# Optimization experiments

Measured on AMD Instinct MI355X. Metric: run time of the kernel, lower is better.

## Reference

```python
import math
import jax
import jax.numpy as jnp
from jax import lax
import numpy as np

D_MODEL = 1024
BATCH = 1
SEQ = 16384
DEPTH = 2
DEC_BATCH = 16
DEC_SEQ = 2048

HEAD_DIM = 64
DN_HEADS = 4
DN_WIDTH = DN_HEADS * HEAD_DIM
DN_CHUNK = 64
CONV_WIDTH = 5
DIL_HEADS = 4
DIL_WIDTH = DIL_HEADS * HEAD_DIM
DIL_PATTERNS = ((128, 1), (512, 4), (2048, 16))
SSM_WIDTH = 256
SSM_GROUP = 16
SSM_GROUPS = SSM_WIDTH // SSM_GROUP
SSM_STATE = 64
NA_HEADS = 4
NA_WIDTH = NA_HEADS * HEAD_DIM
GRID_W = 64
NA_WIN_R = 8
NA_WIN_C = 16

MIX_WIDTH = DN_WIDTH + DIL_WIDTH + SSM_WIDTH + NA_WIDTH
IN_SIZES = (3 * DN_WIDTH, DN_WIDTH, 2 * DN_HEADS, 2 * DN_HEADS, 3 * DIL_WIDTH, SSM_WIDTH, 3 * NA_WIDTH)
IN_COLS = 3 * DN_WIDTH + DN_WIDTH + 4 * DN_HEADS + 3 * DIL_WIDTH + SSM_WIDTH + 3 * NA_WIDTH
D_FF = 4 * D_MODEL
ROPE_THETA = 10000.0
EPS = 1e-6
NEG = -1e30


def rms_norm(x, w):
    xf = x.astype(jnp.float32)
    y = xf * lax.rsqrt(jnp.mean(xf * xf, axis=-1, keepdims=True) + EPS)
    return (y * w.astype(jnp.float32)).astype(x.dtype)


def l2_normalise(t):
    return t * lax.rsqrt(jnp.sum(t * t, axis=-1, keepdims=True) + EPS)


def rotary_tables(seq):
    inv_freq = ROPE_THETA ** (-jnp.arange(0, HEAD_DIM, 2, dtype=jnp.float32) / HEAD_DIM)
    ang = jnp.arange(seq, dtype=jnp.float32)[:, None] * inv_freq[None, :]
    return jnp.cos(ang), jnp.sin(ang)


def rotary(t, cos, sin):
    t1, t2 = jnp.split(t, 2, axis=-1)
    c, s = cos[None, :, None, :], sin[None, :, None, :]
    return jnp.concatenate([t1 * c - t2 * s, t2 * c + t1 * s], axis=-1)


def split_heads3(t, heads):
    bsz, seq, _ = t.shape
    q, k, v = jnp.split(t, 3, axis=-1)
    return (q.reshape(bsz, seq, heads, HEAD_DIM), k.reshape(bsz, seq, heads, HEAD_DIM),
            v.reshape(bsz, seq, heads, HEAD_DIM))


def centred_depthwise_conv(x, w):
    ch = x.shape[-1]
    half = w.shape[0] // 2
    return lax.conv_general_dilated(x, w[:, None, :], window_strides=(1,), padding=[(half, half)],
                                    dimension_numbers=('NWC', 'WIO', 'NWC'), feature_group_count=ch)


def delta_rule_chunked(q, k, v, g, beta):
    bsz, heads, seq, hd = q.shape
    n = seq // DN_CHUNK
    q, k, v = (t.reshape(bsz, heads, n, DN_CHUNK, hd) for t in (q, k, v))
    g = g.reshape(bsz, heads, n, DN_CHUNK)
    beta = beta.reshape(bsz, heads, n, DN_CHUNK)
    gam = jnp.cumsum(g, axis=-1)
    incl = jnp.tril(jnp.ones((DN_CHUNK, DN_CHUNK), dtype=bool))
    strict = jnp.tril(jnp.ones((DN_CHUNK, DN_CHUNK), dtype=bool), -1)
    decay = jnp.exp(jnp.where(incl, gam[..., :, None] - gam[..., None, :], -jnp.inf))
    kb = k * beta[..., None]
    lower = jnp.where(strict, jnp.einsum('bhncd,bhnkd->bhnck', kb, k) * decay, 0.0)
    eye = jnp.eye(DN_CHUNK, dtype=q.dtype)
    rhs = jnp.concatenate([v * beta[..., None], kb * jnp.exp(gam)[..., None]], axis=-1)
    sol = lax.linalg.triangular_solve(eye + lower, rhs, left_side=True, lower=True, unit_diagonal=True)
    u, w = jnp.split(sol, 2, axis=-1)
    attn = jnp.einsum('bhncd,bhnkd->bhnck', q, k) * decay
    qg = q * jnp.exp(gam)[..., None]
    kd = k * jnp.exp(gam[..., -1:] - gam)[..., None]
    gl = jnp.exp(gam[..., -1])

    def step(state, xs):
        qg_i, kd_i, u_i, w_i, attn_i, gl_i = xs
        v_new = u_i - jnp.einsum('bhcd,bhde->bhce', w_i, state)
        o = jnp.einsum('bhcd,bhde->bhce', qg_i, state) + jnp.einsum('bhck,bhke->bhce', attn_i, v_new)
        state = state * gl_i[..., None, None] + jnp.einsum('bhcd,bhce->bhde', kd_i, v_new)
        return state, o

    xs = tuple(jnp.moveaxis(t, 2, 0) for t in (qg, kd, u, w, attn, gl))
    state0 = jnp.zeros((bsz, heads, hd, hd), q.dtype)
    _, o = lax.scan(step, state0, xs)
    return jnp.moveaxis(o, 0, 2).reshape(bsz, heads, seq, hd)


def deltanet_mixer(qkv, gate, a_in, b_in, conv_w, a_log, dt_bias, norm_w):
    bsz, seq, _ = qkv.shape
    qkv = jax.nn.silu(centred_depthwise_conv(qkv, conv_w.astype(jnp.float32)))
    q, k, v = split_heads3(qkv, DN_HEADS)
    q, k, v = (t.transpose(0, 2, 1, 3) for t in (q, k, v))
    q = l2_normalise(q) * HEAD_DIM ** -0.5
    k = l2_normalise(k)
    a_in = a_in.reshape(bsz, seq, 2, DN_HEADS)
    b_in = b_in.reshape(bsz, seq, 2, DN_HEADS)
    g = -jnp.exp(a_log.astype(jnp.float32)) * jax.nn.softplus(a_in + dt_bias.astype(jnp.float32))
    beta = jax.nn.sigmoid(b_in)
    g = g.transpose(2, 0, 3, 1)
    beta = beta.transpose(2, 0, 3, 1)
    flip = lambda t: jnp.flip(t, axis=2)
    o_f = delta_rule_chunked(q, k, v, g[0], beta[0])
    o_b = flip(delta_rule_chunked(flip(q), flip(k), flip(v), flip(g[1]), flip(beta[1])))
    o = (o_f + o_b).transpose(0, 2, 1, 3)
    o = rms_norm(o, norm_w) * jax.nn.silu(gate.reshape(bsz, seq, DN_HEADS, HEAD_DIM))
    return o.reshape(bsz, seq, DN_WIDTH)


def dilated_branch(q, k, v, dil, half):
    bsz, seq, heads, hd = q.shape
    length = seq // dil
    nb = -(-length // half)
    lp = nb * half

    def by_residue(t, lo, hi):
        t = t.reshape(bsz, length, dil, heads, hd).transpose(0, 2, 1, 3, 4)
        return jnp.pad(t, ((0, 0), (0, 0), (lo, hi), (0, 0), (0, 0)))

    qr = by_residue(q, 0, lp - length).reshape(bsz, dil, nb, half, heads, hd)
    kr = by_residue(k, half, lp - length + half).reshape(bsz, dil, nb + 2, half, heads, hd)
    vr = by_residue(v, half, lp - length + half).reshape(bsz, dil, nb + 2, half, heads, hd)
    band = lambda t: jnp.concatenate([t[:, :, :-2], t[:, :, 1:-1], t[:, :, 2:]], axis=3)
    kb, vb = band(kr), band(vr)
    mq = jnp.arange(nb)[:, None] * half + jnp.arange(half)[None, :]
    mk = jnp.arange(nb)[:, None] * half - half + jnp.arange(3 * half)[None, :]
    ok = ((jnp.abs(mk[:, None, :] - mq[:, :, None]) <= half)
          & (mk[:, None, :] >= 0) & (mk[:, None, :] < length))
    s = jnp.einsum('bgnqhd,bgnkhd->bgnhqk', qr, kb) * hd ** -0.5
    s = jnp.where(ok[None, None, :, None], s, NEG)
    m = jnp.max(s, axis=-1)
    p = jnp.exp(s - m[..., None])
    l = jnp.sum(p, axis=-1)
    o = jnp.einsum('bgnhqk,bgnkhd->bgnqhd', p, vb) / jnp.swapaxes(l, -1, -2)[..., None]
    o = o.reshape(bsz, dil, lp, heads, hd)[:, :, :length].transpose(0, 2, 1, 3, 4).reshape(bsz, seq, heads, hd)
    back = lambda t: jnp.swapaxes(t, -1, -2).reshape(bsz, dil, lp, heads)[:, :, :length].transpose(0, 2, 1, 3).reshape(bsz, seq, heads)
    return o, back(m), back(l)


def dilated_attention(q, k, v):
    outs, maxes, dens = [], [], []
    for window, dil in DIL_PATTERNS:
        o, m, l = dilated_branch(q, k, v, dil, window // (2 * dil))
        outs.append(o)
        maxes.append(m)
        dens.append(l)
    o, m, l = jnp.stack(outs), jnp.stack(maxes), jnp.stack(dens)
    wgt = l * jnp.exp(m - jnp.max(m, axis=0, keepdims=True))
    return jnp.sum(wgt[..., None] * o, axis=0) / jnp.sum(wgt, axis=0)[..., None]


def complex_affine_combine(e1, e2):
    a1r, a1i, b1r, b1i = e1
    a2r, a2i, b2r, b2i = e2
    return (a2r * a1r - a2i * a1i, a2r * a1i + a2i * a1r,
            a2r * b1r - a2i * b1i + b2r, a2r * b1i + a2i * b1r + b2i)


def s5_direction(u, lam_re, lam_im, log_dt, b_re, b_im, c_re, c_im, reverse):
    seq = u.shape[1]
    dt = jnp.exp(log_dt)[:, None]
    mag = jnp.exp(lam_re * dt)
    ar, ai = mag * jnp.cos(lam_im * dt), mag * jnp.sin(lam_im * dt)
    den = lam_re * lam_re + lam_im * lam_im
    fr = ((ar - 1.0) * lam_re + ai * lam_im) / den
    fi = (ai * lam_re - (ar - 1.0) * lam_im) / den
    bbr = fr[..., None] * b_re - fi[..., None] * b_im
    bbi = fr[..., None] * b_im + fi[..., None] * b_re
    xr = jnp.einsum('bsgp,gnp->bsgn', u, bbr)
    xi = jnp.einsum('bsgp,gnp->bsgn', u, bbi)
    shape = (1, seq) + ar.shape
    elems = (jnp.broadcast_to(ar, shape), jnp.broadcast_to(ai, shape), xr, xi)
    _, _, hr, hi = lax.associative_scan(complex_affine_combine, elems, reverse=reverse, axis=1)
    return jnp.einsum('bsgn,gpn->bsgp', hr, c_re) - jnp.einsum('bsgn,gpn->bsgp', hi, c_im)


def s5_mixer(u, lam_re, lam_im, log_dt, b_re, b_im, c_re, c_im, d_skip, glu_w, glu_b):
    bsz, seq, _ = u.shape
    f = lambda t: t.astype(jnp.float32)
    ug = u.reshape(bsz, seq, SSM_GROUPS, SSM_GROUP)
    y = (s5_direction(ug, f(lam_re[0]), f(lam_im[0]), f(log_dt[0]), f(b_re[0]), f(b_im[0]), f(c_re[0]), f(c_im[0]), False)
         + s5_direction(ug, f(lam_re[1]), f(lam_im[1]), f(log_dt[1]), f(b_re[1]), f(b_im[1]), f(c_re[1]), f(c_im[1]), True))
    y = y.reshape(bsz, seq, SSM_WIDTH) + f(d_skip) * u
    z = jax.nn.gelu(y)
    return z * jax.nn.sigmoid(z @ f(glu_w) + f(glu_b))


def neighbourhood_attention(q, k, v, rpb):
    bsz, seq, heads, hd = q.shape
    rows = seq // GRID_W
    wr = min(NA_WIN_R, rows)
    grid = lambda t: t.reshape(bsz, rows, GRID_W, heads, hd)
    qg, kg, vg = grid(q), grid(k), grid(v)
    r = jnp.arange(rows)
    ridx = jnp.clip(r - wr // 2, 0, rows - wr)[:, None] + jnp.arange(wr)[None, :]
# ... rest of the reference not shown
```

## Files before the change

kernel.hip:

```cpp
#include <hip/hip_runtime.h>
#include <hip/hip_cooperative_groups.h>
#include <cstdio>
namespace cg = cooperative_groups;

#ifndef MULTI_LAUNCH
#define MULTI_LAUNCH 0
#endif

typedef unsigned short bf16_t;
typedef __attribute__((ext_vector_type(8))) short bf16x8;
typedef __attribute__((ext_vector_type(4))) float f32x4;

constexpr size_t T = 49152;
constexpr int SMEM_BYTES = 72 * 1024;
constexpr int NPHASE = 18;

constexpr size_t SZ_WIN1 = 2944ull * 1024 * 2;
constexpr size_t SZ_WOUT1 = 1024ull * 1024 * 2;
constexpr size_t SZ_WFF = 4096ull * 1024 * 2;
constexpr size_t SZ_WGLU1 = 256ull * 256 * 2;
constexpr size_t OFF_WIN = 0;
constexpr size_t OFF_WOUT = OFF_WIN + 2 * SZ_WIN1;
constexpr size_t OFF_WFF1 = OFF_WOUT + 2 * SZ_WOUT1;
constexpr size_t OFF_WFF2 = OFF_WFF1 + 2 * SZ_WFF;
constexpr size_t OFF_WGLU = OFF_WFF2 + 2 * SZ_WFF;
constexpr size_t OFF_ROPE = OFF_WGLU + 2 * SZ_WGLU1;
constexpr size_t OFF_S5P = OFF_ROPE + 2ull * 16384 * 32 * 4;
constexpr size_t SZ_S5P = 2ull * 2 * 16 * 64 * 34 * 4;
constexpr size_t OFF_CTR = OFF_S5P + SZ_S5P;
constexpr size_t OFF_CARRY = OFF_CTR + 256;
constexpr size_t SZ_CARRY = 768ull * 2 * 16 * 64 * 2 * 4;
constexpr size_t OFF_ACT = OFF_CARRY + SZ_CARRY;
// ... 45 lines not shown
  return row < 16384 ? p.in[0] + row * 1024 : p.in[1] + (row - 16384) * 1024;
}

__device__ __forceinline__ int win_src_col(int n) {
  if (n < 256) return 768 + n;
  if (n < 512) return 1040 + (n - 256);
  if (n < 768) return 1808 + (n - 512);
  if (n < 1024) return 2064 + (n - 768);
  if (n < 1792) return n - 1024;
  if (n < 2304) return 1296 + (n - 1792);
  if (n < 2816) return 2320 + (n - 2304);
  if (n < 2832) return 1024 + (n - 2816);
  return -1;
}

__device__ __forceinline__ int opaque_tid() { int t = threadIdx.x; asm volatile("" : "+v"(t)); return t; }

__device__ void prep_phase(const P& p, char* smem) {
  float* sm = (float*)smem;
  const int tid = opaque_tid(), tx = tid & 31, ty = tid >> 5;
  constexpr int NT_IN = 32 * 92, NT_OUT = 32 * 32, NT_FF1 = 32 * 128, NT_FF2 = 128 * 32, NT_GLU = 8 * 8;
  constexpr int PER_L = NT_IN + NT_OUT + NT_FF1 + NT_FF2 + NT_GLU;
  for (int job = blockIdx.x; job < 2 * PER_L; job += gridDim.x) {
    int l = job / PER_L, j = job % PER_L;
    const float* src; bf16_t* dst; const float* scale = nullptr; int K, N, ntn; bool perm = false;
    if (j < NT_IN) {
      src = p.in[3] + (size_t)l * 1024 * 2832; dst = (bf16_t*)(p.ws + OFF_WIN + l * SZ_WIN1);
      K = 1024; N = 2832; ntn = 92; scale = p.in[2] + l * 1024; perm = true;
    } else if ((j -= NT_IN) < NT_OUT) {
      src = p.in[19] + (size_t)l * 1024 * 1024; dst = (bf16_t*)(p.ws + OFF_WOUT + l * SZ_WOUT1);
      K = 1024; N = 1024; ntn = 32;
    } else if ((j -= NT_OUT) < NT_FF1) {
      src = p.in[21] + (size_t)l * 1024 * 4096; dst = (bf16_t*)(p.ws + OFF_WFF1 + l * SZ_WFF);
      K = 1024; N = 4096; ntn = 128; scale = p.in[20] + l * 1024;
    } else if ((j -= NT_FF1) < NT_FF2) {
      src = p.in[22] + (size_t)l * 4096 * 1024; dst = (bf16_t*)(p.ws + OFF_WFF2 + l * SZ_WFF);
      K = 4096; N = 1024; ntn = 32;
    } else {
      j -= NT_FF2;
      src = p.in[16] + (size_t)l * 256 * 256; dst = (bf16_t*)(p.ws + OFF_WGLU + l * SZ_WGLU1);
      K = 256; N = 256; ntn = 8;
    }
    int kt = j / ntn, nt = j % ntn;
// ... 40 lines not shown
    float fi = (ai * lre - arm1 * lim) / den;
    float* o = s5p + (size_t)i * 34;
    o[0] = ar; o[1] = ai;
    for (int q = 0; q < 16; ++q) {
      float br = p.in[11][(size_t)i * 16 + q], bi = p.in[12][(size_t)i * 16 + q];
      o[2 + q] = fr * br - fi * bi;
      o[18 + q] = fr * bi + fi * br;
    }
  }
  if (blockIdx.x == 0 && tid < 64) ((int*)(p.ws + OFF_CTR))[tid] = 0;
}

template <int MODE>
__device__ void gemm_phase(const P& p, int layer, char* smem) {
  constexpr int K = (MODE == 3) ? 4096 : (MODE == 4) ? 256 : 1024;
  constexpr int NTN = (MODE == 0) ? 23 : (MODE == 1) ? 8 : (MODE == 2) ? 32 : (MODE == 3) ? 8 : 2;
  constexpr bool AF32 = (MODE == 0 || MODE == 2);
  constexpr int NK = K / 64;
  const int tid = opaque_tid(), lane = tid & 63, wid = tid >> 6, wm = wid >> 1, wn = wid & 1;
  const int lr = lane & 15, lq = lane >> 4;
  bf16_t* sA = (bf16_t*)smem;
  bf16_t* sB = (bf16_t*)(smem + 32768);
  float* sRstd = (float*)(smem + 65536);
  const bf16_t* Bt;
  if (MODE == 0) Bt = (const bf16_t*)(p.ws + OFF_WIN + layer * SZ_WIN1);
  else if (MODE == 1) Bt = (const bf16_t*)(p.ws + OFF_WOUT + layer * SZ_WOUT1);
  else if (MODE == 2) Bt = (const bf16_t*)(p.ws + OFF_WFF1 + layer * SZ_WFF);
  else if (MODE == 3) Bt = (const bf16_t*)(p.ws + OFF_WFF2 + layer * SZ_WFF);
  else Bt = (const bf16_t*)(p.ws + OFF_WGLU + layer * SZ_WGLU1);
  const bf16_t* A16 = (MODE == 1) ? (const bf16_t*)(p.ws + OFF_ZMIX)
                    : (MODE == 3) ? (const bf16_t*)(p.ws + OFF_H)
                                  : (const bf16_t*)(p.ws + OFF_ZC);
  const int c8 = tid & 7, r0 = tid >> 3;
  const int G = gridDim.x;
  int vb = blockIdx.x;
  if ((G & 7) == 0) vb = (blockIdx.x & 7) * (G >> 3) + (blockIdx.x >> 3);
  constexpr int total = 384 * NTN;

  if (vb >= total) return;
  constexpr int DIST = AF32 ? 1 : 2;
  float4 ra0a, ra0b, ra1a, ra1b, ra2a, ra2b, ra3a, ra3b;
  uint4 rhX0, rhX1, rhX2, rhX3, rbX0, rbX1, rbX2, rbX3;
  uint4 rhY0, rhY1, rhY2, rhY3, rbY0, rbY1, rbY2, rbY3;
  const float* abase = nullptr;
  const bf16_t* abase16 = nullptr;
  const bf16_t* bbase = nullptr;
  float ss[4] = {0.f, 0.f, 0.f, 0.f};
  int lt = vb, lk = 0;
  bool lvalid = true;
#define SET_PTRS(tt_) { \
    const int mt_ = (tt_) / NTN, nt_ = (tt_) % NTN; \
    const size_t rr_ = (size_t)mt_ * 128 + r0; \
    if (AF32) { \
      if (MODE == 0 && layer == 0) abase = xin_row(p, rr_) + c8 * 8; \
      else abase = p.out + rr_ * 1024 + c8 * 8; \
    } else { abase16 = A16 + rr_ * K + c8 * 8; } \
    bbase = Bt + ((size_t)nt_ * 128 + r0) * K + c8 * 8; }
#define LD_I(i, RA, RB2, RH, RB) \
    if (AF32) { RA = *(const float4*)(abase + i * 32 * 1024 + ko); RB2 = *(const float4*)(abase + i * 32 * 1024 + ko + 4); } \
    else { RH = *(const uint4*)(abase16 + (size_t)i * 32 * K + ko); } \
    RB = *(const uint4*)(bbase + (size_t)i * 32 * K + ko);
#define LOAD_STAGE(S_) { if (lvalid) { const int ko = lk * 64; \
    LD_I(0, ra0a, ra0b, rh##S_##0, rb##S_##0) LD_I(1, ra1a, ra1b, rh##S_##1, rb##S_##1) \
    LD_I(2, ra2a, ra2b, rh##S_##2, rb##S_##2) LD_I(3, ra3a, ra3b, rh##S_##3, rb##S_##3) } \
    if (++lk == NK) { lk = 0; lt += G; lvalid = lt < total; if (lvalid) SET_PTRS(lt) } }
#define ST_I(i, RA, RB2, RH, RB) { \
    int row = r0 + 32 * i; \
    int off = sbuf_ * 8192 + row * 64 + ((c8 ^ (row & 7)) * 8); \
    uint4 av; \
    if (AF32) { \
      float4 x0 = RA, x1 = RB2; \
      ss[i] += x0.x * x0.x + x0.y * x0.y + x0.z * x0.z + x0.w * x0.w + x1.x * x1.x + x1.y * x1.y + x1.z * x1.z + x1.w * x1.w; \
      av.x = pack2(x0.x, x0.y); av.y = pack2(x0.z, x0.w); av.z = pack2(x1.x, x1.y); av.w = pack2(x1.z, x1.w); \
    } else { av = RH; } \
    *(uint4*)(sA + off) = av; \
    *(uint4*)(sB + off) = RB; }
#define STORE_STAGE(S_, b_) { const int sbuf_ = (b_); \
    ST_I(0, ra0a, ra0b, rh##S_##0, rb##S_##0) ST_I(1, ra1a, ra1b, rh##S_##1, rb##S_##1) \
    ST_I(2, ra2a, ra2b, rh##S_##2, rb##S_##2) ST_I(3, ra3a, ra3b, rh##S_##3, rb##S_##3) }
#define COMPUTE_STAGE(b_) { \
    const bf16_t* cA = sA + (b_) * 8192; \
    const bf16_t* cB = sB + (b_) * 8192; \
    _Pragma("unroll") for (int kk = 0; kk < 2; ++kk) { \
      bf16x8 af[4], bfr[4]; \
      const int chunk = kk * 4 + lq; \
      _Pragma("unroll") for (int mi = 0; mi < 4; ++mi) { \
        int row = wm * 64 + mi * 16 + lr; \
        af[mi] = *(const bf16x8*)(cA + row * 64 + ((chunk ^ (row & 7)) * 8)); } \
      _Pragma("unroll") for (int ni = 0; ni < 4; ++ni) { \
        int row = wn * 64 + ni * 16 + lr; \
        bfr[ni] = *(const bf16x8*)(cB + row * 64 + ((chunk ^ (row & 7)) * 8)); } \
      _Pragma("unroll") for (int mi = 0; mi < 4; ++mi) \
        _Pragma("unroll") for (int ni = 0; ni < 4; ++ni) \
          acc[mi][ni] = __builtin_amdgcn_mfma_f32_16x16x32_bf16(af[mi], bfr[ni], acc[mi][ni], 0, 0, 0); } }
  SET_PTRS(lt)
  LOAD_STAGE(X)
  if (DIST == 2) LOAD_STAGE(Y)
  STORE_STAGE(X, 0)
  __syncthreads();
  int t = vb;
  int buf = 0;
#pragma unroll 1
  while (true) {
    const int m_tile = t / NTN, n_tile = t % NTN;
    const size_t row0 = (size_t)m_tile * 128;
    const int t_next = t + G;
    f32x4 acc[4][4];
#pragma unroll
    for (int a = 0; a < 4; ++a)
#pragma unroll
      for (int b = 0; b < 4; ++b) acc[a][b] = (f32x4){0.f, 0.f, 0.f, 0.f};
    float ssd[4] = {0.f, 0.f, 0.f, 0.f};
#pragma unroll 1
    for (int kt = 0; kt < NK; kt += (DIST == 2 ? 2 : 1)) {
      if (DIST == 2) {
        LOAD_STAGE(X)
        COMPUTE_STAGE(0)
        STORE_STAGE(Y, 1)
        __syncthreads();
        LOAD_STAGE(Y)
        COMPUTE_STAGE(1)
        STORE_STAGE(X, 0)
        __syncthreads();
      } else {
        LOAD_STAGE(X)
        COMPUTE_STAGE(buf)
        if (kt + 1 == NK) {
#pragma unroll
          for (int i = 0; i < 4; ++i) { ssd[i] = ss[i]; ss[i] = 0.f; }
        }
        STORE_STAGE(X, buf ^ 1)
        __syncthreads();
        buf ^= 1;
      }
    }
    if (AF32) {
#pragma unroll
      for (int i = 0; i < 4; ++i) {
        float s = ssd[i];
        s += __shfl_xor(s, 1); s += __shfl_xor(s, 2); s += __shfl_xor(s, 4);
        if (c8 == 0) sRstd[r0 + 32 * i] = rsqrtf(s * (1.f / 1024.f) + 1e-6f);
      }
      __syncthreads();
    }
    if (MODE == 0) {
      if (n_tile == 22) {
        if (wn == 0) {
          float* AB = (float*)(p.ws + OFF_AB);
#pragma unroll
          for (int mi = 0; mi < 4; ++mi)
#pragma unroll
            for (int j = 0; j < 4; ++j) {
              int rl = wm * 64 + mi * 16 + lq * 4 + j;
              AB[(row0 + rl) * 16 + lr] = acc[mi][0][j] * sRstd[rl];
            }
        }
      } else {
        const bool rot = (n_tile == 2 || n_tile == 3 || n_tile == 14 || n_tile == 15);
        const float scl = (n_tile == 2 || n_tile == 3 || n_tile == 6 || n_tile == 7) ? 0.125f : 1.f;
        bf16_t* dst; int ld, cbase;
        if (n_tile < 8) { dst = (bf16_t*)(p.ws + OFF_ZMIX); ld = 1024; cbase = n_tile * 128; }
        else if (n_tile < 14) { dst = (bf16_t*)(p.ws + OFF_ZDN); ld = 768; cbase = (n_tile - 8) * 128; }
        else if (n_tile < 18) { dst = (bf16_t*)(p.ws + OFF_ZDIL); ld = 512; cbase = (n_tile - 14) * 128; }
        else { dst = (bf16_t*)(p.ws + OFF_ZNA); ld = 512; cbase = (n_tile - 18) * 128; }
        const float* cosT = (const float*)(p.ws + OFF_ROPE);
        const float* sinT = cosT + 16384 * 32;
#pragma unroll
        for (int mi = 0; mi < 4; ++mi)
#pragma unroll
          for (int j = 0; j < 4; ++j) {
            int rl = wm * 64 + mi * 16 + lq * 4 + j;
            size_t grow = row0 + rl;
            float r = sRstd[rl];
            float v[4];
#pragma unroll
            for (int ni = 0; ni < 4; ++ni) v[ni] = acc[mi][ni][j] * r;
            if (rot) {
              int pos = grow < 16384 ? (int)grow : (int)((grow - 16384) & 2047);
#pragma unroll
              for (int ni = 0; ni < 2; ++ni) {
                int f = ni * 16 + lr;
                float c = cosT[pos * 32 + f], s = sinT[pos * 32 + f];
                float t1 = v[ni], t2 = v[ni + 2];
                v[ni] = t1 * c - t2 * s;
                v[ni + 2] = t2 * c + t1 * s;
              }
            }
#pragma unroll
            for (int ni = 0; ni < 4; ++ni)
              dst[grow * ld + cbase + wn * 64 + ni * 16 + lr] = f2bf(v[ni] * scl);
          }
      }
    } else {
#pragma unroll
      for (int mi = 0; mi < 4; ++mi)
#pragma unroll
        for (int j = 0; j < 4; ++j) {
          int rl = wm * 64 + mi * 16 + lq * 4 + j;
          size_t grow = row0 + rl;
#pragma unroll
          for (int ni = 0; ni < 4; ++ni) {
            int col = n_tile * 128 + wn * 64 + ni * 16 + lr;
            float a = acc[mi][ni][j];
            if (MODE == 1 || MODE == 3) {
              float* xo = p.out + grow * 1024 + col;
              float xr = (MODE == 1 && layer == 0) ? xin_row(p, grow)[col] : *xo;
              *xo = xr + a;
            } else if (MODE == 2) {
              float v = fmaxf(a * sRstd[rl], 0.f);
              ((bf16_t*)(p.ws + OFF_H))[grow * 4096 + col] = f2bf(v * v);
            } else {
              float zc = bf2f(((const bf16_t*)(p.ws + OFF_ZC))[grow * 256 + col]);
              float g = a + p.in[17][layer * 256 + col];
              ((bf16_t*)(p.ws + OFF_ZMIX))[grow * 1024 + 512 + col] = f2bf(zc * sigmoidf_(g));
            }
          }
        }
    }
    if (t_next >= total) break;
    t = t_next;
  }
#undef SET_PTRS
#undef LD_I
#undef LOAD_STAGE
#undef ST_I
#undef STORE_STAGE
#undef COMPUTE_STAGE
}

__device__ void dn_intra(const P& p, int layer, int item, char* smem) {
  const int tid = opaque_tid(), lane = tid & 63, w = tid >> 6;
  const int c = item >> 2, h = item & 3;
  const int tok0 = c * 64;
  int s0, s1; seq_bounds(tok0, s0, s1);
  float* sK = (float*)smem;
  float* sV = sK + 64 * 65;
  float* sL = sV + 64 * 64;
  float* sGam = sL + 2 * 64 * 64;
  float* sBeta = sGam + 128;
  const bf16_t* ZDN = (const bf16_t*)(p.ws + OFF_ZDN);
  bf16_t* QK = (bf16_t*)(p.ws + OFF_QK);
  float* AB = (float*)(p.ws + OFF_AB);
  {
    float cw[3][5];
#pragma unroll
    for (int part = 0; part < 3; ++part)
#pragma unroll
      for (int j = 0; j < 5; ++j)
        cw[part][j] = p.in[4][((size_t)layer * 5 + j) * 768 + part * 256 + h * 64 + lane];
#pragma unroll 1
    for (int tl = w * 16; tl < w * 16 + 16; ++tl) {
      int tok = tok0 + tl;
      float a3[3] = {0.f, 0.f, 0.f};
#pragma unroll
      for (int j = 0; j < 5; ++j) {
        int tt = tok + j - 2;
        if (tt >= s0 && tt < s1) {
          const bf16_t* rp = ZDN + (size_t)tt * 768 + h * 64 + lane;
#pragma unroll
          for (int part = 0; part < 3; ++part) a3[part] += cw[part][j] * bf2f(rp[part * 256]);
        }
      }
#pragma unroll
      for (int part = 0; part < 3; ++part) a3[part] = a3[part] * sigmoidf_(a3[part]);
      float qs = wave_sum(a3[0] * a3[0]);
      float ks = wave_sum(a3[1] * a3[1]);
      float qv = a3[0] * rsqrtf(qs + 1e-6f) * 0.125f;
      float kv = a3[1] * rsqrtf(ks + 1e-6f);
      bf16_t qb = f2bf(qv), kb = f2bf(kv);
      QK[(size_t)tok * 512 + h * 64 + lane] = qb;
      QK[(size_t)tok * 512 + 256 + h * 64 + lane] = kb;
      sK[tl * 65 + lane] = bf2f(kb);
      sV[tl * 64 + lane] = a3[2];
    }
  }
  if (w < 2) {
// ... 156 lines not shown
  }
  l = l * alpha + ls;
#pragma unroll
  for (int dt = 0; dt < 4; ++dt) { o[dt][0] *= alpha; o[dt][1] *= alpha; o[dt][2] *= alpha; o[dt][3] *= alpha; }
#pragma unroll
  for (int kt = 0; kt < NKT; ++kt) {
    const int vo = ks.vtoff(i0 + kt * 16) + quad * 4;
#pragma unroll
    for (int dt = 0; dt < 4; ++dt) {
      bf16x4 a = *(const bf16x4*)(vt + (dt * 16 + lr) * rs + vo);
      o[dt] = __builtin_amdgcn_mfma_f32_16x16x16bf16_1k(a, pb[kt], o[dt], 0, 0, 0);
    }
  }
}

__device__ __forceinline__ void stage_vt(const bf16_t* Vg, int base, int stride, int nkeys, int s0, int s1, bf16_t* vt, int rs, int tid) {
  for (int idx = tid; idx < nkeys * 8; idx += 256) {
    const int key = idx % nkeys, chunk = idx / nkeys;
    const int tk = min(max(base + stride * key, s0), s1 - 1);
    uint4 v = *(const uint4*)(Vg + (size_t)tk * 512 + chunk * 8);
    bf16_t* d = vt + (chunk * 8) * rs + key;
    d[0] = (bf16_t)(v.x & 0xffff); d[rs] = (bf16_t)(v.x >> 16);
    d[2 * rs] = (bf16_t)(v.y & 0xffff); d[3 * rs] = (bf16_t)(v.y >> 16);
    d[4 * rs] = (bf16_t)(v.z & 0xffff); d[5 * rs] = (bf16_t)(v.z >> 16);
    d[6 * rs] = (bf16_t)(v.w & 0xffff); d[7 * rs] = (bf16_t)(v.w >> 16);
  }
}

__device__ __forceinline__ void attn_store(bf16_t* dst, float l, const f32x4 (&o)[4], int quad) {
  l += __shfl_xor(l, 16);
  l += __shfl_xor(l, 32);
// ... 16 lines not shown
  bf16_t* ZMIX = (bf16_t*)(p.ws + OFF_ZMIX);
  const bf16_t* Kg = (const bf16_t*)(p.ws + OFF_ZDIL) + h * 64;
  const bf16_t* Vg = Kg + 256;
#pragma unroll 1
  for (int ci = 0; ci < 4; ++ci) {
    const int c = 4 * w + ci;
    const int tq = t0 + c + 16 * lr;
    bf16_t* qp = ZMIX + (size_t)tq * 1024 + 256 + h * 64;
    const bf16x8 q0 = *(const bf16x8*)(qp + quad * 8);
    const bf16x8 q1 = *(const bf16x8*)(qp + 32 + quad * 8);
    float m = -1e30f, l = 0.f;
    f32x4 o[4];
#pragma unroll
    for (int dt = 0; dt < 4; ++dt) o[dt] = (f32x4){0.f, 0.f, 0.f, 0.f};
    __syncthreads();
    stage_vt(Vg, t0 - 64, 1, 384, s0, s1, vt, 392, tid);
    __syncthreads();
    {
      DilKeys ks{t0 - 64, 1, tq, s0, s1, 0};
#pragma unroll 1
      for (int hb = 0; hb < 2; ++hb) attn_block<12>(q0, q1, Kg, ks, hb * 192, vt, 392, m, l, o, lr, quad);
    }
    __syncthreads();
    stage_vt(Vg, t0 - 256 + ci, 4, 192, s0, s1, vt, 200, tid);
    __syncthreads();
    {
      DilKeys ks{t0 - 256 + ci, 4, tq, s0, s1, 0};
      attn_block<12>(q0, q1, Kg, ks, 0, vt, 200, m, l, o, lr, quad);
    }
#pragma unroll 1
    for (int st = 0; st < 2; ++st) {
      __syncthreads();
#pragma unroll 1
      for (int ww = 0; ww < 4; ++ww)
        stage_vt(Vg, t0 - 1024 + 4 * ww + ci + 16 * (st * 80), 16, 80, s0, s1, vt + ww * 64 * 88, 88, tid);
      __syncthreads();
      DilKeys ks{t0 - 1024 + c, 16, tq, s0, s1, st * 80};
      attn_block<5>(q0, q1, Kg, ks, st * 80, vt + w * 64 * 88, 88, m, l, o, lr, quad);
    }
    attn_store(qp, l, o, quad);
  }
}

__device__ void na_item(const P& p, int layer, int item, char* smem) {
  const int tid = opaque_tid(), lane = tid & 63, w = tid >> 6, lr = lane & 15, quad = lane >> 4;
  const int R = item >> 2, h = item & 3;
  const int tr0 = R * 64;
  int s0, s1; seq_bounds(tr0, s0, s1);
  const int r = (tr0 - s0) >> 6, rows = (s1 - s0) >> 6;
  const int rstart = min(max(r - 4, 0), rows - 8);
  bf16_t* vt = (bf16_t*)smem;
  bf16_t* ZMIX = (bf16_t*)(p.ws + OFF_ZMIX);
  const bf16_t* Kg = (const bf16_t*)(p.ws + OFF_ZNA) + h * 64;
  const bf16_t* Vg = Kg + 256;
  const int c = 16 * w + lr;
  const int tq = tr0 + c;
  bf16_t* qp = ZMIX + (size_t)tq * 1024 + 768 + h * 64;
  const bf16x8 q0 = *(const bf16x8*)(qp + quad * 8);
  const bf16x8 q1 = *(const bf16x8*)(qp + 32 + quad * 8);
  __syncthreads();
  stage_vt(Vg, s0 + rstart * 64, 1, 512, s0, s1, vt, 520, tid);
  __syncthreads();
  const int cl = min(max(16 * w - 8, 0), 32);
  NaKeys ks{s0 + rstart * 64 + cl, cl, c, min(max(c - 8, 0), 48), rstart - r + 7, p.in[18] + (size_t)(layer * 4 + h) * 15 * 31};
  float m = -1e30f, l = 0.f;
  f32x4 o[4];
#pragma unroll
  for (int dt = 0; dt < 4; ++dt) o[dt] = (f32x4){0.f, 0.f, 0.f, 0.f};
#pragma unroll 1
  for (int hb = 0; hb < 2; ++hb) attn_block<8>(q0, q1, Kg, ks, hb * 128, vt, 520, m, l, o, lr, quad);
  attn_store(qp, l, o, quad);
}

__device__ void dn_scan(const P& p, int item, char* smem) {
  const int tid = opaque_tid(), lane = tid & 63, w = tid >> 6, lr = lane & 15, quad = lane >> 4;
  int dir, h, chunk0, nch;
// ... 24 lines not shown
    rk##slot##_1 = *(const uint4*)(KT + ((size_t)(c_ * 4 + h) * 64 + lrow + 32) * 64 + lch * 8); \
    rg##slot = AB[(tok0_ + (tid & 63)) * 16 + dir * 4 + h]; }
#define SCAN_STORE(slot, buf) { \
    char* b_ = smem + (buf) * BUF; \
    *(uint4*)(b_ + (lrow * RS + lch * 8) * 2) = rw##slot##_0; \
    *(uint4*)(b_ + ((lrow + 32) * RS + lch * 8) * 2) = rw##slot##_1; \
    *(uint4*)(b_ + 64 * RS * 2 + (lrow * RS + lch * 8) * 2) = rk##slot##_0; \
    *(uint4*)(b_ + 64 * RS * 2 + ((lrow + 32) * RS + lch * 8) * 2) = rk##slot##_1; \
    *(uint4*)(b_ + 2 * 64 * RS * 2 + (lrow * RS + lch * 8) * 2) = ru##slot##_0; \
    *(uint4*)(b_ + 2 * 64 * RS * 2 + ((lrow + 32) * RS + lch * 8) * 2) = ru##slot##_1; \
    if (tid < 64) ((float*)(b_ + 3 * 64 * RS * 2))[tid] = rg##slot; }
#define SCAN_STEP(slotn, step) { \
    SCAN_STORE(slotn, ((step) + 1) & 1) \
    SCAN_LOAD(slotn, (step) + 5) \
    scan_compute(step); \
    __syncthreads(); }
  auto scan_compute = [&](int step) {
    const int c = dir ? chunk0 + nch - 1 - step : chunk0 + step;
    const size_t tok0 = (size_t)c * 64;
    const char* b = smem + (step & 1) * BUF;
    const bf16_t* sW = (const bf16_t*)b;
    const bf16_t* sK = (const bf16_t*)(b + 64 * RS * 2);
    const bf16_t* sU = (const bf16_t*)(b + 2 * 64 * RS * 2);
    const float* sG = (const float*)(b + 3 * 64 * RS * 2);
    const float glog = sG[dir ? 0 : 63];
    const float gl = __expf(glog);
    f32x4 vn[4];
    bf16x4 sb[4];
#pragma unroll
    for (int dt = 0; dt < 4; ++dt) {
      unsigned u0 = pack2(-S[dt][0], -S[dt][1]), u1 = pack2(-S[dt][2], -S[dt][3]);
// ... 54 lines not shown
#undef SCAN_STORE
#undef SCAN_STEP
}

__device__ void dn_out(const P& p, int layer, int item, char* smem) {
  const int tid = opaque_tid(), lane = tid & 63, w = tid >> 6, lr = lane & 15, quad = lane >> 4;
  const int c = item >> 2, h = item & 3;
  const int tok0 = c * 64;
  bf16_t* vtf = (bf16_t*)smem;
  bf16_t* vtb = vtf + 64 * 72;
  float* sG = (float*)(vtb + 64 * 72);
  const bf16_t* QK = (const bf16_t*)(p.ws + OFF_QK);
  const float* AB = (const float*)(p.ws + OFF_AB);
  const bf16_t* UW = (const bf16_t*)(p.ws + OFF_UW);
  __syncthreads();
  stage_vt(UW + h * 64, tok0, 1, 64, tok0, tok0 + 64, vtf, 72, tid);
  stage_vt(UW + T * 512 + h * 64, tok0, 1, 64, tok0, tok0 + 64, vtb, 72, tid);
  if (tid < 128) { int dir = tid >> 6, t = tid & 63; sG[dir * 64 + t] = AB[(size_t)(tok0 + t) * 16 + dir * 4 + h]; }
  const int qi = 16 * w + lr;
  const bf16_t* qp = QK + (size_t)(tok0 + qi) * 512 + h * 64;
  const bf16x8 q0 = *(const bf16x8*)(qp + quad * 8);
  const bf16x8 q1 = *(const bf16x8*)(qp + 32 + quad * 8);
  f32x4 s[4];
#pragma unroll
  for (int kt = 0; kt < 4; ++kt) {
    const bf16x8* kp = (const bf16x8*)(QK + (size_t)(tok0 + kt * 16 + lr) * 512 + 256 + h * 64 + quad * 8);
    bf16x8 a0 = kp[0], a1 = kp[4];
    f32x4 z = (f32x4){0.f, 0.f, 0.f, 0.f};
    z = __builtin_amdgcn_mfma_f32_16x16x32_bf16(a0, q0, z, 0, 0, 0);
    s[kt] = __builtin_amdgcn_mfma_f32_16x16x32_bf16(a1, q1, z, 0, 0, 0);
  }
  f32x4 o[4];
// ... 350 lines not shown
```

Before: 8.979 ms.

## Widen GEMM tiles to 128x256 with K-step 32, stage conv inputs in LDS

The persistent GEMM phases now use 128x256 output tiles with a 32-wide K step: each wave holds a 4x8 accumulator array, the LDS swizzle is reworked, and the packed W_in is padded to 3072 columns so its column count divides the new tile width. A lighter barrier (waitcnt lgkm plus s_barrier) replaces __syncthreads in the GEMM and scan loops. The DeltaNet short convolution first stages a zero-padded token window into shared memory instead of doing bounds-checked global loads for every tap. stage_vt is templated on the key count so its loop bounds are compile-time constants. The wider tile cuts A-operand refetch but doubles accumulator registers and halves the K per stage, which could lower occupancy or expose more latency.

Result: faster. 8.444 ms (-6.0%).

```diff
diff --git a/kernel.hip b/kernel.hip
--- a/kernel.hip
+++ b/kernel.hip
@@ -15,7 +15,7 @@
 constexpr int SMEM_BYTES = 72 * 1024;
 constexpr int NPHASE = 18;
 
-constexpr size_t SZ_WIN1 = 2944ull * 1024 * 2;
+constexpr size_t SZ_WIN1 = 3072ull * 1024 * 2;
 constexpr size_t SZ_WOUT1 = 1024ull * 1024 * 2;
 constexpr size_t SZ_WFF = 4096ull * 1024 * 2;
 constexpr size_t SZ_WGLU1 = 256ull * 256 * 2;
@@ -91,19 +91,24 @@
   return -1;
 }
 
+__device__ __forceinline__ void lds_barrier() {
+  asm volatile("s_waitcnt lgkmcnt(0)" ::: "memory");
+  __builtin_amdgcn_s_barrier();
+  asm volatile("" ::: "memory");
+}
 __device__ __forceinline__ int opaque_tid() { int t = threadIdx.x; asm volatile("" : "+v"(t)); return t; }
 
 __device__ void prep_phase(const P& p, char* smem) {
   float* sm = (float*)smem;
   const int tid = opaque_tid(), tx = tid & 31, ty = tid >> 5;
-  constexpr int NT_IN = 32 * 92, NT_OUT = 32 * 32, NT_FF1 = 32 * 128, NT_FF2 = 128 * 32, NT_GLU = 8 * 8;
+  constexpr int NT_IN = 32 * 96, NT_OUT = 32 * 32, NT_FF1 = 32 * 128, NT_FF2 = 128 * 32, NT_GLU = 8 * 8;
   constexpr int PER_L = NT_IN + NT_OUT + NT_FF1 + NT_FF2 + NT_GLU;
   for (int job = blockIdx.x; job < 2 * PER_L; job += gridDim.x) {
     int l = job / PER_L, j = job % PER_L;
     const float* src; bf16_t* dst; const float* scale = nullptr; int K, N, ntn; bool perm = false;
     if (j < NT_IN) {
       src = p.in[3] + (size_t)l * 1024 * 2832; dst = (bf16_t*)(p.ws + OFF_WIN + l * SZ_WIN1);
-      K = 1024; N = 2832; ntn = 92; scale = p.in[2] + l * 1024; perm = true;
+      K = 1024; N = 2832; ntn = 96; scale = p.in[2] + l * 1024; perm = true;
     } else if ((j -= NT_IN) < NT_OUT) {
       src = p.in[19] + (size_t)l * 1024 * 1024; dst = (bf16_t*)(p.ws + OFF_WOUT + l * SZ_WOUT1);
       K = 1024; N = 1024; ntn = 32;
@@ -174,14 +179,14 @@
 template <int MODE>
 __device__ void gemm_phase(const P& p, int layer, char* smem) {
   constexpr int K = (MODE == 3) ? 4096 : (MODE == 4) ? 256 : 1024;
-  constexpr int NTN = (MODE == 0) ? 23 : (MODE == 1) ? 8 : (MODE == 2) ? 32 : (MODE == 3) ? 8 : 2;
+  constexpr int NTN = (MODE == 0) ? 12 : (MODE == 1) ? 4 : (MODE == 2) ? 16 : (MODE == 3) ? 4 : 1;
   constexpr bool AF32 = (MODE == 0 || MODE == 2);
-  constexpr int NK = K / 64;
+  constexpr int NK = K / 32;
   const int tid = opaque_tid(), lane = tid & 63, wid = tid >> 6, wm = wid >> 1, wn = wid & 1;
   const int lr = lane & 15, lq = lane >> 4;
   bf16_t* sA = (bf16_t*)smem;
-  bf16_t* sB = (bf16_t*)(smem + 32768);
-  float* sRstd = (float*)(smem + 65536);
+  bf16_t* sB = (bf16_t*)(smem + 16384);
+  float* sRstd = (float*)(smem + 49152);
   const bf16_t* Bt;
   if (MODE == 0) Bt = (const bf16_t*)(p.ws + OFF_WIN + layer * SZ_WIN1);
   else if (MODE == 1) Bt = (const bf16_t*)(p.ws + OFF_WOUT + layer * SZ_WOUT1);
@@ -191,68 +196,73 @@
   const bf16_t* A16 = (MODE == 1) ? (const bf16_t*)(p.ws + OFF_ZMIX)
                     : (MODE == 3) ? (const bf16_t*)(p.ws + OFF_H)
                                   : (const bf16_t*)(p.ws + OFF_ZC);
-  const int c8 = tid & 7, r0 = tid >> 3;
+  const int c4 = tid & 3, r0 = tid >> 2;
   const int G = gridDim.x;
   int vb = blockIdx.x;
   if ((G & 7) == 0) vb = (blockIdx.x & 7) * (G >> 3) + (blockIdx.x >> 3);
   constexpr int total = 384 * NTN;
-
   if (vb >= total) return;
-  constexpr int DIST = AF32 ? 1 : 2;
-  float4 ra0a, ra0b, ra1a, ra1b, ra2a, ra2b, ra3a, ra3b;
-  uint4 rhX0, rhX1, rhX2, rhX3, rbX0, rbX1, rbX2, rbX3;
-  uint4 rhY0, rhY1, rhY2, rhY3, rbY0, rbY1, rbY2, rbY3;
+  constexpr int DIST = 1;
+  float4 ra0a, ra0b, ra1a, ra1b;
+  uint4 rhX0, rhX1, rbX0, rbX1, rbX2, rbX3;
+  uint4 rhY0, rhY1, rbY0, rbY1, rbY2, rbY3;
   const float* abase = nullptr;
   const bf16_t* abase16 = nullptr;
   const bf16_t* bbase = nullptr;
-  float ss[4] = {0.f, 0.f, 0.f, 0.f};
+  float ss[2] = {0.f, 0.f};
   int lt = vb, lk = 0;
   bool lvalid = true;
 #define SET_PTRS(tt_) { \
     const int mt_ = (tt_) / NTN, nt_ = (tt_) % NTN; \
     const size_t rr_ = (size_t)mt_ * 128 + r0; \
     if (AF32) { \
-      if (MODE == 0 && layer == 0) abase = xin_row(p, rr_) + c8 * 8; \
-      else abase = p.out + rr_ * 1024 + c8 * 8; \
-    } else { abase16 = A16 + rr_ * K + c8 * 8; } \
-    bbase = Bt + ((size_t)nt_ * 128 + r0) * K + c8 * 8; }
-#define LD_I(i, RA, RB2, RH, RB) \
-    if (AF32) { RA = *(const float4*)(abase + i * 32 * 1024 + ko); RB2 = *(const float4*)(abase + i * 32 * 1024 + ko + 4); } \
-    else { RH = *(const uint4*)(abase16 + (size_t)i * 32 * K + ko); } \
-    RB = *(const uint4*)(bbase + (size_t)i * 32 * K + ko);
-#define LOAD_STAGE(S_) { if (lvalid) { const int ko = lk * 64; \
-    LD_I(0, ra0a, ra0b, rh##S_##0, rb##S_##0) LD_I(1, ra1a, ra1b, rh##S_##1, rb##S_##1) \
-    LD_I(2, ra2a, ra2b, rh##S_##2, rb##S_##2) LD_I(3, ra3a, ra3b, rh##S_##3, rb##S_##3) } \
+      if (MODE == 0 && layer == 0) abase = xin_row(p, rr_) + c4 * 8; \
+      else abase = p.out + rr_ * 1024 + c4 * 8; \
+    } else { abase16 = A16 + rr_ * K + c4 * 8; } \
+    bbase = Bt + ((size_t)nt_ * 256 + r0) * K + c4 * 8; }
+#define LOAD_STAGE(S_) { if (lvalid) { const int ko = lk * 32; \
+    if (AF32) { \
+      ra0a = *(const float4*)(abase + ko); ra0b = *(const float4*)(abase + ko + 4); \
+      ra1a = *(const float4*)(abase + 64 * 1024 + ko); ra1b = *(const float4*)(abase + 64 * 1024 + ko + 4); \
+    } else { \
+      rh##S_##0 = *(const uint4*)(abase16 + ko); rh##S_##1 = *(const uint4*)(abase16 + (size_t)64 * K + ko); \
+    } \
+    rb##S_##0 = *(const uint4*)(bbase + ko); rb##S_##1 = *(const uint4*)(bbase + (size_t)64 * K + ko); \
+    rb##S_##2 = *(const uint4*)(bbase + (size_t)128 * K + ko); rb##S_##3 = *(const uint4*)(bbase + (size_t)192 * K + ko); } \
     if (++lk == NK) { lk = 0; lt += G; lvalid = lt < total; if (lvalid) SET_PTRS(lt) } }
-#define ST_I(i, RA, RB2, RH, RB) { \
-    int row = r0 + 32 * i; \
-    int off = sbuf_ * 8192 + row * 64 + ((c8 ^ (row & 7)) * 8); \
-    uint4 av; \
+#define LOFF(row_) ((row_) * 32 + ((c4 ^ (((row_) >> 1) & 3)) * 8))
+#define CVT8(x0, x1) make_uint4(pack2(x0.x, x0.y), pack2(x0.z, x0.w), pack2(x1.x, x1.y), pack2(x1.z, x1.w))
+#define STORE_STAGE(S_, b_) { \
+    bf16_t* dA_ = sA + (b_) * 4096; bf16_t* dB_ = sB + (b_) * 8192; \
     if (AF32) { \
-      float4 x0 = RA, x1 = RB2; \
-      ss[i] += x0.x * x0.x + x0.y * x0.y + x0.z * x0.z + x0.w * x0.w + x1.x * x1.x + x1.y * x1.y + x1.z * x1.z + x1.w * x1.w; \
-      av.x = pack2(x0.x, x0.y); av.y = pack2(x0.z, x0.w); av.z = pack2(x1.x, x1.y); av.w = pack2(x1.z, x1.w); \
-    } else { av = RH; } \
-    *(uint4*)(sA + off) = av; \
-    *(uint4*)(sB + off) = RB; }
-#define STORE_STAGE(S_, b_) { const int sbuf_ = (b_); \
-    ST_I(0, ra0a, ra0b, rh##S_##0, rb##S_##0) ST_I(1, ra1a, ra1b, rh##S_##1, rb##S_##1) \
-    ST_I(2, ra2a, ra2b, rh##S_##2, rb##S_##2) ST_I(3, ra3a, ra3b, rh##S_##3, rb##S_##3) }
+      ss[0] += ra0a.x * ra0a.x + ra0a.y * ra0a.y + ra0a.z * ra0a.z + ra0a.w * ra0a.w + ra0b.x * ra0b.x + ra0b.y * ra0b.y + ra0b.z * ra0b.z + ra0b.w * ra0b.w; \
+      ss[1] += ra1a.x * ra1a.x + ra1a.y * ra1a.y + ra1a.z * ra1a.z + ra1a.w * ra1a.w + ra1b.x * ra1b.x + ra1b.y * ra1b.y + ra1b.z * ra1b.z + ra1b.w * ra1b.w; \
+      *(uint4*)(dA_ + LOFF(r0)) = CVT8(ra0a, ra0b); \
+      *(uint4*)(dA_ + LOFF(r0 + 64)) = CVT8(ra1a, ra1b); \
+    } else { \
+      *(uint4*)(dA_ + LOFF(r0)) = rh##S_##0; \
+      *(uint4*)(dA_ + LOFF(r0 + 64)) = rh##S_##1; \
+    } \
+    *(uint4*)(dB_ + LOFF(r0)) = rb##S_##0; \
+    *(uint4*)(dB_ + LOFF(r0 + 64)) = rb##S_##1; \
+    *(uint4*)(dB_ + LOFF(r0 + 128)) = rb##S_##2; \
+    *(uint4*)(dB_ + LOFF(r0 + 192)) = rb##S_##3; }
 #define COMPUTE_STAGE(b_) { \
-    const bf16_t* cA = sA + (b_) * 8192; \
+    const bf16_t* cA = sA + (b_) * 4096; \
     const bf16_t* cB = sB + (b_) * 8192; \
-    _Pragma("unroll") for (int kk = 0; kk < 2; ++kk) { \
-      bf16x8 af[4], bfr[4]; \
-      const int chunk = kk * 4 + lq; \
-      _Pragma("unroll") for (int mi = 0; mi < 4; ++mi) { \
-        int row = wm * 64 + mi * 16 + lr; \
-        af[mi] = *(const bf16x8*)(cA + row * 64 + ((chunk ^ (row & 7)) * 8)); } \
+    bf16x8 af[4]; \
+    _Pragma("unroll") for (int mi = 0; mi < 4; ++mi) { \
+      int row = wm * 64 + mi * 16 + lr; \
+      af[mi] = *(const bf16x8*)(cA + row * 32 + ((lq ^ ((row >> 1) & 3)) * 8)); } \
+    _Pragma("unroll") for (int nh = 0; nh < 2; ++nh) { \
+      bf16x8 bfr[4]; \
       _Pragma("unroll") for (int ni = 0; ni < 4; ++ni) { \
-        int row = wn * 64 + ni * 16 + lr; \
-        bfr[ni] = *(const bf16x8*)(cB + row * 64 + ((chunk ^ (row & 7)) * 8)); } \
+        int row = wn * 128 + (nh * 4 + ni) * 16 + lr; \
+        bfr[ni] = *(const bf16x8*)(cB + row * 32 + ((lq ^ ((row >> 1) & 3)) * 8)); } \
       _Pragma("unroll") for (int mi = 0; mi < 4; ++mi) \
         _Pragma("unroll") for (int ni = 0; ni < 4; ++ni) \
-          acc[mi][ni] = __builtin_amdgcn_mfma_f32_16x16x32_bf16(af[mi], bfr[ni], acc[mi][ni], 0, 0, 0); } }
+          acc[mi][nh * 4 + ni] = __builtin_amdgcn_mfma_f32_16x16x32_bf16(af[mi], bfr[ni], acc[mi][nh * 4 + ni], 0, 0, 0); \
+      if (nh == 0) __builtin_amdgcn_sched_barrier(0); } }
   SET_PTRS(lt)
   LOAD_STAGE(X)
   if (DIST == 2) LOAD_STAGE(Y)
@@ -265,90 +275,90 @@
     const int m_tile = t / NTN, n_tile = t % NTN;
     const size_t row0 = (size_t)m_tile * 128;
     const int t_next = t + G;
-    f32x4 acc[4][4];
+    f32x4 acc[4][8];
 #pragma unroll
     for (int a = 0; a < 4; ++a)
 #pragma unroll
-      for (int b = 0; b < 4; ++b) acc[a][b] = (f32x4){0.f, 0.f, 0.f, 0.f};
-    float ssd[4] = {0.f, 0.f, 0.f, 0.f};
+      for (int b = 0; b < 8; ++b) acc[a][b] = (f32x4){0.f, 0.f, 0.f, 0.f};
+    float ssd[2] = {0.f, 0.f};
 #pragma unroll 1
     for (int kt = 0; kt < NK; kt += (DIST == 2 ? 2 : 1)) {
       if (DIST == 2) {
         LOAD_STAGE(X)
         COMPUTE_STAGE(0)
         STORE_STAGE(Y, 1)
-        __syncthreads();
+        lds_barrier();
         LOAD_STAGE(Y)
         COMPUTE_STAGE(1)
         STORE_STAGE(X, 0)
-        __syncthreads();
+        lds_barrier();
       } else {
         LOAD_STAGE(X)
         COMPUTE_STAGE(buf)
-        if (kt + 1 == NK) {
-#pragma unroll
-          for (int i = 0; i < 4; ++i) { ssd[i] = ss[i]; ss[i] = 0.f; }
-        }
+        if (kt + 1 == NK) { ssd[0] = ss[0]; ssd[1] = ss[1]; ss[0] = 0.f; ss[1] = 0.f; }
         STORE_STAGE(X, buf ^ 1)
-        __syncthreads();
+        lds_barrier();
         buf ^= 1;
       }
     }
     if (AF32) {
 #pragma unroll
-      for (int i = 0; i < 4; ++i) {
+      for (int i = 0; i < 2; ++i) {
         float s = ssd[i];
-        s += __shfl_xor(s, 1); s += __shfl_xor(s, 2); s += __shfl_xor(s, 4);
-        if (c8 == 0) sRstd[r0 + 32 * i] = rsqrtf(s * (1.f / 1024.f) + 1e-6f);
+        s += __shfl_xor(s, 1); s += __shfl_xor(s, 2);
+        if (c4 == 0) sRstd[r0 + 64 * i] = rsqrtf(s * (1.f / 1024.f) + 1e-6f);
       }
       __syncthreads();
     }
+    const int nt = n_tile * 2 + wn;
+    int lqe = lq, lre = lr;
+    asm volatile("" : "+v"(lqe), "+v"(lre));
     if (MODE == 0) {
-      if (n_tile == 22) {
-        if (wn == 0) {
-          float* AB = (float*)(p.ws + OFF_AB);
-#pragma unroll
-          for (int mi = 0; mi < 4; ++mi)
-#pragma unroll
-            for (int j = 0; j < 4; ++j) {
-              int rl = wm * 64 + mi * 16 + lq * 4 + j;
-              AB[(row0 + rl) * 16 + lr] = acc[mi][0][j] * sRstd[rl];
-            }
-        }
-      } else {
-        const bool rot = (n_tile == 2 || n_tile == 3 || n_tile == 14 || n_tile == 15);
-        const float scl = (n_tile == 2 || n_tile == 3 || n_tile == 6 || n_tile == 7) ? 0.125f : 1.f;
+      if (nt == 22) {
+        float* AB = (float*)(p.ws + OFF_AB);
+#pragma unroll
+        for (int mi = 0; mi < 4; ++mi)
+#pragma unroll
+          for (int j = 0; j < 4; ++j) {
+            int rl = wm * 64 + mi * 16 + lqe * 4 + j;
+            AB[(row0 + rl) * 16 + lre] = acc[mi][0][j] * sRstd[rl];
+          }
+      } else if (nt < 22) {
+        const bool rot = (nt == 2 || nt == 3 || nt == 14 || nt == 15);
+        const float scl = (nt == 2 || nt == 3 || nt == 6 || nt == 7) ? 0.125f : 1.f;
         bf16_t* dst; int ld, cbase;
-        if (n_tile < 8) { dst = (bf16_t*)(p.ws + OFF_ZMIX); ld = 1024; cbase = n_tile * 128; }
-        else if (n_tile < 14) { dst = (bf16_t*)(p.ws + OFF_ZDN); ld = 768; cbase = (n_tile - 8) * 128; }
-        else if (n_tile < 18) { dst = (bf16_t*)(p.ws + OFF_ZDIL); ld = 512; cbase = (n_tile - 14) * 128; }
-        else { dst = (bf16_t*)(p.ws + OFF_ZNA); ld = 512; cbase = (n_tile - 18) * 128; }
+        if (nt < 8) { dst = (bf16_t*)(p.ws + OFF_ZMIX); ld = 1024; cbase = nt * 128; }
+        else if (nt < 14) { dst = (bf16_t*)(p.ws + OFF_ZDN); ld = 768; cbase = (nt - 8) * 128; }
+        else if (nt < 18) { dst = (bf16_t*)(p.ws + OFF_ZDIL); ld = 512; cbase = (nt - 14) * 128; }
+        else { dst = (bf16_t*)(p.ws + OFF_ZNA); ld = 512; cbase = (nt - 18) * 128; }
         const float* cosT = (const float*)(p.ws + OFF_ROPE);
         const float* sinT = cosT + 16384 * 32;
 #pragma unroll
         for (int mi = 0; mi < 4; ++mi)
 #pragma unroll
           for (int j = 0; j < 4; ++j) {
-            int rl = wm * 64 + mi * 16 + lq * 4 + j;
+            int rl = wm * 64 + mi * 16 + lqe * 4 + j;
             size_t grow = row0 + rl;
             float r = sRstd[rl];
-            float v[4];
-#pragma unroll
-            for (int ni = 0; ni < 4; ++ni) v[ni] = acc[mi][ni][j] * r;
+            float v[8];
+#pragma unroll
+            for (int ni = 0; ni < 8; ++ni) v[ni] = acc[mi][ni][j] * r;
             if (rot) {
               int pos = grow < 16384 ? (int)grow : (int)((grow - 16384) & 2047);
 #pragma unroll
-              for (int ni = 0; ni < 2; ++ni) {
-                int f = ni * 16 + lr;
-                float c = cosT[pos * 32 + f], s = sinT[pos * 32 + f];
-                float t1 = v[ni], t2 = v[ni + 2];
-                v[ni] = t1 * c - t2 * s;
-                v[ni + 2] = t2 * c + t1 * s;
-              }
+              for (int hh = 0; hh < 2; ++hh)
+#pragma unroll
+                for (int n2 = 0; n2 < 2; ++n2) {
+                  int f = n2 * 16 + lre;
+                  float c = cosT[pos * 32 + f], s = sinT[pos * 32 + f];
+                  float t1 = v[hh * 4 + n2], t2 = v[hh * 4 + n2 + 2];
+                  v[hh * 4 + n2] = t1 * c - t2 * s;
+                  v[hh * 4 + n2 + 2] = t2 * c + t1 * s;
+                }
             }
 #pragma unroll
-            for (int ni = 0; ni < 4; ++ni)
-              dst[grow * ld + cbase + wn * 64 + ni * 16 + lr] = f2bf(v[ni] * scl);
+            for (int ni = 0; ni < 8; ++ni)
+              dst[grow * ld + cbase + ni * 16 + lre] = f2bf(v[ni] * scl);
           }
       }
     } else {
@@ -356,11 +366,11 @@
       for (int mi = 0; mi < 4; ++mi)
 #pragma unroll
         for (int j = 0; j < 4; ++j) {
-          int rl = wm * 64 + mi * 16 + lq * 4 + j;
+          int rl = wm * 64 + mi * 16 + lqe * 4 + j;
           size_t grow = row0 + rl;
 #pragma unroll
-          for (int ni = 0; ni < 4; ++ni) {
-            int col = n_tile * 128 + wn * 64 + ni * 16 + lr;
+          for (int ni = 0; ni < 8; ++ni) {
+            int col = nt * 128 + ni * 16 + lre;
             float a = acc[mi][ni][j];
             if (MODE == 1 || MODE == 3) {
               float* xo = p.out + grow * 1024 + col;
@@ -381,9 +391,9 @@
     t = t_next;
   }
 #undef SET_PTRS
-#undef LD_I
 #undef LOAD_STAGE
-#undef ST_I
+#undef LOFF
+#undef CVT8
 #undef STORE_STAGE
 #undef COMPUTE_STAGE
 }
@@ -401,6 +411,15 @@
   const bf16_t* ZDN = (const bf16_t*)(p.ws + OFF_ZDN);
   bf16_t* QK = (bf16_t*)(p.ws + OFF_QK);
   float* AB = (float*)(p.ws + OFF_AB);
+  bf16_t* sRaw = (bf16_t*)sL;
+  for (int idx = tid; idx < 68 * 24; idx += 256) {
+    const int r = idx / 24, cc = idx % 24;
+    const int tt = tok0 + r - 2;
+    uint4 v = make_uint4(0u, 0u, 0u, 0u);
+    if (tt >= s0 && tt < s1) v = *(const uint4*)(ZDN + (size_t)tt * 768 + (cc >> 3) * 256 + h * 64 + (cc & 7) * 8);
+    *(uint4*)(sRaw + r * 192 + cc * 8) = v;
+  }
+  __syncthreads();
   {
     float cw[3][5];
 #pragma unroll
@@ -408,18 +427,15 @@
 #pragma unroll
       for (int j = 0; j < 5; ++j)
         cw[part][j] = p.in[4][((size_t)layer * 5 + j) * 768 + part * 256 + h * 64 + lane];
-#pragma unroll 1
+#pragma unroll 2
     for (int tl = w * 16; tl < w * 16 + 16; ++tl) {
       int tok = tok0 + tl;
       float a3[3] = {0.f, 0.f, 0.f};
 #pragma unroll
       for (int j = 0; j < 5; ++j) {
-        int tt = tok + j - 2;
-        if (tt >= s0 && tt < s1) {
-          const bf16_t* rp = ZDN + (size_t)tt * 768 + h * 64 + lane;
-#pragma unroll
-          for (int part = 0; part < 3; ++part) a3[part] += cw[part][j] * bf2f(rp[part * 256]);
-        }
+        const bf16_t* rp = sRaw + (tl + j) * 192 + lane;
+#pragma unroll
+        for (int part = 0; part < 3; ++part) a3[part] += cw[part][j] * bf2f(rp[part * 64]);
       }
 #pragma unroll
       for (int part = 0; part < 3; ++part) a3[part] = a3[part] * sigmoidf_(a3[part]);
@@ -606,7 +622,9 @@
   }
 }
 
-__device__ __forceinline__ void stage_vt(const bf16_t* Vg, int base, int stride, int nkeys, int s0, int s1, bf16_t* vt, int rs, int tid) {
+template <int NKEYS>
+__device__ __forceinline__ void stage_vt(const bf16_t* Vg, int base, int stride, int s0, int s1, bf16_t* vt, int rs, int tid) {
+  constexpr int nkeys = NKEYS;
   for (int idx = tid; idx < nkeys * 8; idx += 256) {
     const int key = idx % nkeys, chunk = idx / nkeys;
     const int tk = min(max(base + stride * key, s0), s1 - 1);
@@ -653,7 +671,7 @@
 #pragma unroll
     for (int dt = 0; dt < 4; ++dt) o[dt] = (f32x4){0.f, 0.f, 0.f, 0.f};
     __syncthreads();
-    stage_vt(Vg, t0 - 64, 1, 384, s0, s1, vt, 392, tid);
+    stage_vt<384>(Vg, t0 - 64, 1, s0, s1, vt, 392, tid);
     __syncthreads();
     {
       DilKeys ks{t0 - 64, 1, tq, s0, s1, 0};
@@ -661,7 +679,7 @@
       for (int hb = 0; hb < 2; ++hb) attn_block<12>(q0, q1, Kg, ks, hb * 192, vt, 392, m, l, o, lr, quad);
     }
     __syncthreads();
-    stage_vt(Vg, t0 - 256 + ci, 4, 192, s0, s1, vt, 200, tid);
+    stage_vt<192>(Vg, t0 - 256 + ci, 4, s0, s1, vt, 200, tid);
     __syncthreads();
     {
       DilKeys ks{t0 - 256 + ci, 4, tq, s0, s1, 0};
@@ -672,7 +690,7 @@
       __syncthreads();
 #pragma unroll 1
       for (int ww = 0; ww < 4; ++ww)
-        stage_vt(Vg, t0 - 1024 + 4 * ww + ci + 16 * (st * 80), 16, 80, s0, s1, vt + ww * 64 * 88, 88, tid);
+        stage_vt<80>(Vg, t0 - 1024 + 4 * ww + ci + 16 * (st * 80), 16, s0, s1, vt + ww * 64 * 88, 88, tid);
       __syncthreads();
       DilKeys ks{t0 - 1024 + c, 16, tq, s0, s1, st * 80};
       attn_block<5>(q0, q1, Kg, ks, st * 80, vt + w * 64 * 88, 88, m, l, o, lr, quad);
@@ -698,7 +716,7 @@
   const bf16x8 q0 = *(const bf16x8*)(qp + quad * 8);
   const bf16x8 q1 = *(const bf16x8*)(qp + 32 + quad * 8);
   __syncthreads();
-  stage_vt(Vg, s0 + rstart * 64, 1, 512, s0, s1, vt, 520, tid);
+  stage_vt<512>(Vg, s0 + rstart * 64, 1, s0, s1, vt, 520, tid);
   __syncthreads();
   const int cl = min(max(16 * w - 8, 0), 32);
   NaKeys ks{s0 + rstart * 64 + cl, cl, c, min(max(c - 8, 0), 48), rstart - r + 7, p.in[18] + (size_t)(layer * 4 + h) * 15 * 31};
@@ -753,7 +771,7 @@
     SCAN_STORE(slotn, ((step) + 1) & 1) \
     SCAN_LOAD(slotn, (step) + 5) \
     scan_compute(step); \
-    __syncthreads(); }
+    lds_barrier(); }
   auto scan_compute = [&](int step) {
     const int c = dir ? chunk0 + nch - 1 - step : chunk0 + step;
     const size_t tok0 = (size_t)c * 64;
@@ -838,8 +856,8 @@
   const float* AB = (const float*)(p.ws + OFF_AB);
   const bf16_t* UW = (const bf16_t*)(p.ws + OFF_UW);
   __syncthreads();
-  stage_vt(UW + h * 64, tok0, 1, 64, tok0, tok0 + 64, vtf, 72, tid);
-  stage_vt(UW + T * 512 + h * 64, tok0, 1, 64, tok0, tok0 + 64, vtb, 72, tid);
+  stage_vt<64>(UW + h * 64, tok0, 1, tok0, tok0 + 64, vtf, 72, tid);
+  stage_vt<64>(UW + T * 512 + h * 64, tok0, 1, tok0, tok0 + 64, vtb, 72, tid);
   if (tid < 128) { int dir = tid >> 6, t = tid & 63; sG[dir * 64 + t] = AB[(size_t)(tok0 + t) * 16 + dir * 4 + h]; }
   const int qi = 16 * w + lr;
   const bf16_t* qp = QK + (size_t)(tok0 + qi) * 512 + h * 64;
```
